# Performance work log

Measured on AMD Instinct MI355X. Metric: run time of the kernel, lower is better.

## Reference

```python
import jax
import jax.numpy as jnp
from jax import lax
import numpy as np

D_MODEL = 1024
BATCH = 16
SEQ = 256
DEPTH = 4
DEC_BATCH = 4
DEC_SEQ = 2048
PAST_LEN = 256

GRID_W = 64
N_MIXERS = 3
N_POOL = len(range(0, DEPTH, N_MIXERS))
N_MLA = len(range(1, DEPTH, N_MIXERS))
N_NA = len(range(2, DEPTH, N_MIXERS))

POOL_WINDOWS = (2, 4, 8, 16)
POOL_GROUPS = len(POOL_WINDOWS)
POOL_GROUP_DIM = D_MODEL // POOL_GROUPS

MLA_HEADS = 8
QK_NOPE = 128
QK_ROPE = 64
V_HEAD = 128
Q_LORA = D_MODEL // 2
KV_LORA = D_MODEL // 4
MLA_WIDTH = MLA_HEADS * V_HEAD
MLA_SCALE = (QK_NOPE + QK_ROPE) ** -0.5

NA_HEADS = 16
NA_HEAD_DIM = 64
NA_WIDTH = NA_HEADS * NA_HEAD_DIM
NA_WIN_R = 8
NA_WIN_C = 16
NA_Q_COLS = 16
NA_K_COLS = 2 * NA_WIN_C
NA_SCALE = NA_HEAD_DIM ** -0.5

Q_BLOCK = 128
ROPE_BASE = 10000.0
LN_EPS = 1e-5
RMS_EPS = 1e-6
NEG_INF = -1e30
DEEPNORM_ALPHA = (2 * DEPTH) ** 0.25
DEEPNORM_BETA = (8 * DEPTH) ** -0.25


def layer_norm(x, g, b):
    xf = x.astype(jnp.float32)
    mu = jnp.mean(xf, -1, keepdims=True)
    var = jnp.mean(jnp.square(xf - mu), -1, keepdims=True)
    return ((xf - mu) * lax.rsqrt(var + LN_EPS) * g + b).astype(x.dtype)


def rms_norm(x, g):
    xf = x.astype(jnp.float32)
    return (xf * lax.rsqrt(jnp.mean(xf * xf, -1, keepdims=True) + RMS_EPS) * g).astype(x.dtype)


def adaln(cond, w, b):
    m = jax.nn.silu(cond) @ w + b
    return jnp.split(m[:, None, :], 3, axis=-1)


def axial_rope(x):
    L, dr = x.shape[1], x.shape[-1]
    nf = dr // 4
    inv = ROPE_BASE ** (-jnp.arange(nf, dtype=jnp.float32) / nf)
    t = jnp.arange(L)
    pos = jnp.stack([t // GRID_W, t % GRID_W], -1).astype(jnp.float32)
    ang = pos[:, :, None] * inv
    shape = (1, L) + (1,) * (x.ndim - 3) + (2, nf)
    cos = jnp.cos(ang).reshape(shape)
    sin = jnp.sin(ang).reshape(shape)
    xs = x.astype(jnp.float32).reshape(x.shape[:-1] + (2, 2 * nf))
    x1, x2 = jnp.split(xs, 2, axis=-1)
    out = jnp.concatenate([x1 * cos - x2 * sin, x1 * sin + x2 * cos], -1)
    return out.reshape(x.shape).astype(x.dtype)


def blocked_attention(q, k, v, scale):
    B, Lq, H, dk = q.shape
    nb = Lq // Q_BLOCK
    qb = q.reshape(B, nb, Q_BLOCK, H, dk).transpose(1, 0, 2, 3, 4)

    def one_block(qblk):
        s = jnp.einsum('bqhd,bkhd->bhqk', qblk, k).astype(jnp.float32) * scale
        p = jax.nn.softmax(s, axis=-1)
        return jnp.einsum('bhqk,bkhd->bqhd', p.astype(v.dtype), v)

    o = lax.map(one_block, qb)
    return o.transpose(1, 0, 2, 3, 4).reshape(B, Lq, H, v.shape[-1])


def pool_branch(h, w_in, w_grp, scale, w_out):
    u, z = jnp.split(h @ w_in, 2, axis=-1)
    B, L, _ = u.shape
    ug = u.reshape(B, L, POOL_GROUPS, POOL_GROUP_DIM).astype(jnp.float32)
    csum = jnp.concatenate([jnp.zeros_like(ug[:, :1]), jnp.cumsum(ug, axis=1)], axis=1)
    t = jnp.arange(L)[:, None]
    w = jnp.array(POOL_WINDOWS)[None, :]
    lo = jnp.clip(t - w // 2, 0, L)
    hi = jnp.clip(t + w - w // 2, 0, L)
    gi = jnp.arange(POOL_GROUPS)[None, :]
    win_sum = csum[:, hi, gi] - csum[:, lo, gi]
    cnt = (hi - lo).astype(jnp.float32)[None, :, :, None]
    mixed = (win_sum / cnt - ug).astype(h.dtype)
    mixed = jnp.einsum('blgc,gcd->blgd', mixed, w_grp).reshape(B, L, D_MODEL) * scale
    return (mixed * jax.nn.silu(z)) @ w_out


def mla_inputs(h, w_in, q_norm, w_uq, kv_norm):
    B, L, _ = h.shape
    cq, ckv, kr, z = jnp.split(h @ w_in, [Q_LORA, Q_LORA + KV_LORA, Q_LORA + KV_LORA + QK_ROPE], axis=-1)
    q = (rms_norm(cq, q_norm) @ w_uq).reshape(B, L, MLA_HEADS, QK_NOPE + QK_ROPE)
    return q, rms_norm(ckv, kv_norm), kr, z


def mla_keys_values(ckv, kr, w_ukv):
    B, L, _ = ckv.shape
    kv = (ckv @ w_ukv).reshape(B, L, MLA_HEADS, QK_NOPE + V_HEAD)
    k_nope, v = jnp.split(kv, [QK_NOPE], axis=-1)
    k = jnp.concatenate([k_nope, jnp.broadcast_to(kr[:, :, None, :], (B, L, MLA_HEADS, QK_ROPE))], axis=-1)
    return k, v


def mla_context(h, w_in, q_norm, w_uq, kv_norm, w_ukv, w_out):
    B, L, _ = h.shape
    q, ckv, kr, z = mla_inputs(h, w_in, q_norm, w_uq, kv_norm)
    k, v = mla_keys_values(ckv, kr, w_ukv)
    o = blocked_attention(q, k, v, MLA_SCALE)
    y = (o.reshape(B, L, MLA_WIDTH) * jax.nn.silu(z)) @ w_out
    return y, ckv, kr


def mla_latent(h, ckv_ctx, kr_ctx, w_in, q_norm, w_uq, kv_norm, w_ukv, w_out):
    B, L, _ = h.shape
    q, ckv, kr, z = mla_inputs(h, w_in, q_norm, w_uq, kv_norm)
    q = jnp.concatenate([q[..., :QK_NOPE], axial_rope(q[..., QK_NOPE:])], axis=-1)
    k_ctx, v_ctx = mla_keys_values(ckv_ctx, kr_ctx, w_ukv)
    k_lat, v_lat = mla_keys_values(ckv, axial_rope(kr), w_ukv)
    k = jnp.concatenate([k_ctx, k_lat], axis=1)
    v = jnp.concatenate([v_ctx, v_lat], axis=1)
    o = blocked_attention(q, k, v, MLA_SCALE)
    return (o.reshape(B, L, MLA_WIDTH) * jax.nn.silu(z)) @ w_out


def na_inputs(h, w_in):
    B, L, _ = h.shape
    q, k, v, z = jnp.split(h @ w_in, 4, axis=-1)
    shp = (B, L, NA_HEADS, NA_HEAD_DIM)
    return q.reshape(shp), k.reshape(shp), v.reshape(shp), z


def na_context(h, w_in, w_out):
    B, L, _ = h.shape
    q, k, v, z = na_inputs(h, w_in)
    o = blocked_attention(q, k, v, NA_SCALE)
    y = (o.reshape(B, L, NA_WIDTH) * jax.nn.silu(z)) @ w_out
    return y, k, v


def neighbourhood_attention(q, k, v, k_ctx, v_ctx, rpb):
    B, L, H, dh = q.shape
    rows = L // GRID_W
    kr = min(NA_WIN_R, rows)
    ncb = GRID_W // NA_Q_COLS
    qcols = np.arange(GRID_W).reshape(ncb, NA_Q_COLS)
    cstart = np.clip(qcols - NA_WIN_C // 2, 0, GRID_W - NA_WIN_C)
    bstart = np.clip(np.arange(ncb) * NA_Q_COLS - NA_WIN_C // 2, 0, GRID_W - NA_K_COLS)
    kcols = bstart[:, None] + np.arange(NA_K_COLS)
    col_valid = (kcols[:, None, :] >= cstart[:, :, None]) & (kcols[:, None, :] < cstart[:, :, None] + NA_WIN_C)
    dc_idx = np.clip(kcols[:, None, :] - qcols[:, :, None] + NA_WIN_C - 1, 0, 2 * NA_WIN_C - 2)
    qg = q.reshape(B, rows, GRID_W, H, dh).transpose(1, 0, 2, 3, 4)
    kg = k.reshape(B, rows, GRID_W, H, dh)
    vg = v.reshape(B, rows, GRID_W, H, dh)
    n_loc = kr * NA_K_COLS

    def row_block(args):
        r, q_r = args
        rs = jnp.clip(r - kr // 2, 0, rows - kr)
        kb = lax.dynamic_slice_in_dim(kg, rs, kr, axis=1)[:, :, kcols]
        vb = lax.dynamic_slice_in_dim(vg, rs, kr, axis=1)[:, :, kcols]
        qb = q_r.reshape(B, ncb, NA_Q_COLS, H, dh)
        s_loc = jnp.einsum('bjqhd,bajkhd->bhjqak', qb, kb).astype(jnp.float32) * NA_SCALE
        dr_idx = rs + jnp.arange(kr) - r + NA_WIN_R - 1
        bias = rpb[:, dr_idx[:, None, None, None], dc_idx[None]]
        s_loc = s_loc + bias.transpose(0, 2, 3, 1, 4)[None].astype(jnp.float32)
        s_loc = jnp.where(col_valid[None, None, :, :, None, :], s_loc, NEG_INF)
        s_loc = s_loc.reshape(B, H, ncb, NA_Q_COLS, n_loc)
        s_ctx = jnp.einsum('bjqhd,bchd->bhjqc', qb, k_ctx).astype(jnp.float32) * NA_SCALE
        p = jax.nn.softmax(jnp.concatenate([s_loc, s_ctx], axis=-1), axis=-1).astype(v.dtype)
        p_loc = p[..., :n_loc].reshape(B, H, ncb, NA_Q_COLS, kr, NA_K_COLS)
        o = jnp.einsum('bhjqak,bajkhd->bjqhd', p_loc, vb) + jnp.einsum('bhjqc,bchd->bjqhd', p[..., n_loc:], v_ctx)
        return o.reshape(B, GRID_W, H, dh)

    o = lax.map(row_block, (jnp.arange(rows), qg))
    return o.transpose(1, 0, 2, 3, 4).reshape(B, L, H * dh)


def na_latent(h, k_ctx, v_ctx, w_in, rpb, w_out):
    q, k, v, z = na_inputs(h, w_in)
    o = neighbourhood_attention(q, k, v, k_ctx, v_ctx, rpb)
    return (o * jax.nn.silu(z)) @ w_out


def setup_inputs(seed: int = 0) -> dict:
    key = jax.random.key(seed)
    ks = jax.random.split(key, 25)
    f32 = jnp.float32
    nrm = lambda k, shape, s=1.0: jax.random.normal(k, shape, f32) * s
    D = D_MODEL
    return {
        'x_prompt': nrm(ks[0], (BATCH, SEQ, D)),
        'x_sample': nrm(ks[1], (DEC_BATCH, DEC_SEQ, D)),
        'cache_mla_ckv': nrm(ks[2], (DEC_BATCH, N_MLA, PAST_LEN, KV_LORA)),
        'cache_mla_krope': nrm(ks[3], (DEC_BATCH, N_MLA, PAST_LEN, QK_ROPE)),
        'cache_na_k': nrm(ks[4], (DEC_BATCH, N_NA, PAST_LEN, NA_HEADS, NA_HEAD_DIM)),
        'cache_na_v': nrm(ks[5], (DEC_BATCH, N_NA, PAST_LEN, NA_HEADS, NA_HEAD_DIM)),
        'c': nrm(ks[6], (DEC_BATCH, D)),
        'c_ctx': nrm(ks[7], (D,)),
        'ada_w': nrm(ks[8], (DEPTH, D, 3 * D), 0.5 * D ** -0.5),
        'ada_b': nrm(ks[9], (DEPTH, 3 * D), 0.02),
        'ln_g': 1.0 + nrm(ks[10], (DEPTH, D), 0.02),
        'ln_b': nrm(ks[11], (DEPTH, D), 0.02),
        'pool_w_in': nrm(ks[12], (N_POOL, D, 2 * D), D ** -0.5),
        'pool_w_grp': nrm(ks[13], (N_POOL, POOL_GROUPS, POOL_GROUP_DIM, POOL_GROUP_DIM), POOL_GROUP_DIM ** -0.5),
        'pool_scale': 1.0 + nrm(ks[14], (N_POOL, D), 0.02),
        'pool_w_out': nrm(ks[15], (N_POOL, D, D), DEEPNORM_BETA * D ** -0.5),
        'mla_w_in': nrm(ks[16], (N_MLA, D, Q_LORA + KV_LORA + QK_ROPE + MLA_WIDTH), D ** -0.5),
        'mla_q_norm': 1.0 + nrm(ks[17], (N_MLA, Q_LORA), 0.02),
        'mla_w_uq': nrm(ks[18], (N_MLA, Q_LORA, MLA_HEADS * (QK_NOPE + QK_ROPE)), Q_LORA ** -0.5),
        'mla_kv_norm': 1.0 + nrm(ks[19], (N_MLA, KV_LORA), 0.02),
        'mla_w_ukv': nrm(ks[20], (N_MLA, KV_LORA, MLA_HEADS * (QK_NOPE + V_HEAD)), KV_LORA ** -0.5),
        'mla_w_out': nrm(ks[21], (N_MLA, MLA_WIDTH, D), DEEPNORM_BETA * MLA_WIDTH ** -0.5),
        'na_w_in': nrm(ks[22], (N_NA, D, 4 * NA_WIDTH), D ** -0.5),
        'na_rpb': nrm(ks[23], (N_NA, NA_HEADS, 2 * NA_WIN_R - 1, 2 * NA_WIN_C - 1), 0.1),
        'na_w_out': nrm(ks[24], (N_NA, NA_WIDTH, D), DEEPNORM_BETA * NA_WIDTH ** -0.5),
    }


def reference(x_prompt, x_sample, cache_mla_ckv, cache_mla_krope, cache_na_k, cache_na_v, c, c_ctx,
              ada_w, ada_b, ln_g, ln_b, pool_w_in, pool_w_grp, pool_scale, pool_w_out,
              mla_w_in, mla_q_norm, mla_w_uq, mla_kv_norm, mla_w_ukv, mla_w_out,
              na_w_in, na_rpb, na_w_out):
    yp = x_prompt
    ys = x_sample
# ... rest of the reference not shown
```

## Files before the change

kernel.hip:

```cpp
#include <hip/hip_runtime.h>
#include <hip/hip_cooperative_groups.h>
#include <stdint.h>
#include <string.h>
#include <stdio.h>
namespace cg = cooperative_groups;

#ifndef MULTI_LAUNCH
#define MULTI_LAUNCH 0
#endif

typedef __attribute__((ext_vector_type(8))) short bf16x8;
typedef __attribute__((ext_vector_type(4))) float f32x4;
typedef __attribute__((ext_vector_type(16))) float f32x16;
typedef __attribute__((ext_vector_type(4))) uint32_t u32x4;
typedef unsigned short u16;
#define DI __device__ __forceinline__
#define MFMA32(a, b, c) __builtin_amdgcn_mfma_f32_32x32x16_bf16((a), (b), (c), 0, 0, 0)
#define MFMA16(a, b, c) __builtin_amdgcn_mfma_f32_16x16x32_bf16((a), (b), (c), 0, 0, 0)

constexpr int TC = 4096, TL = 8192, T = 12288;
constexpr int KVR = 4096 + 4 * 2304;
constexpr float LOG2E = 1.4426950408889634f;
constexpr float ALPHA = 1.681792830507429f;
constexpr float MLA_QS = 0.07216878364870323f * LOG2E;
// ... 40 lines not shown
#define XB_XSUB(j)  (1280 + 64 * (j))
#define XB_XGEN(j)  (2304 + 64 * (j))
#define XB_TOP      3328
#define XB_TOPGEN   3392
#define XCD_BAR_WORDS 3456
#define XB_SPIN_CAP (1u << 22)
#define LAS __attribute__((address_space(3)))
DI unsigned xb_ld(unsigned* p) { return __hip_atomic_load(p, __ATOMIC_RELAXED, __HIP_MEMORY_SCOPE_AGENT); }
DI unsigned xb_add(unsigned* p, unsigned v) { return __hip_atomic_fetch_add(p, v, __ATOMIC_RELAXED, __HIP_MEMORY_SCOPE_AGENT); }
DI unsigned xb_xcc_id() { return (unsigned)__builtin_amdgcn_s_getreg((3 << 11) | 20) & 0xFu; }
#define XB_SPIN(cond, bar) do { unsigned _sp = 0; while (cond) { __builtin_amdgcn_s_sleep(1); \
    if ((++_sp & 255u) == 0u) { if (xb_ld(&(bar)[XB_TMO])) break; if (_sp > XB_SPIN_CAP) { atomicAdd(&(bar)[XB_TMO], 1u); break; } } } } while (0)
struct XcdBarrier { unsigned* bar; unsigned x; unsigned nloc, nx; };
DI XcdBarrier xcd_barrier_post(unsigned* bar) {
  XcdBarrier b; b.bar = bar; b.x = xb_xcc_id(); b.nloc = 0u; b.nx = 0u;
  if (threadIdx.x == 0) (void)xb_add(&bar[XB_XCNT(b.x)], 1u);
  return b;
}
DI void xcd_barrier_complete(unsigned* bar, unsigned x, unsigned& nloc, unsigned& nx) {
  const unsigned G = gridDim.x * gridDim.y * gridDim.z;
  unsigned sum, cnt, mine, sp = 0u;
  for (;;) {
    sum = 0u; cnt = 0u; mine = 0u;
#pragma unroll
    for (unsigned j = 0; j < 16; ++j) { const unsigned c = xb_ld(&bar[XB_XCNT(j)]); sum += c; cnt += (c > 0u) ? 1u : 0u; mine = (j == x) ? c : mine; }
    if (sum == G) break;
    __builtin_amdgcn_s_sleep(1);
    if ((++sp & 255u) == 0u) { if (xb_ld(&bar[XB_TMO])) break; if (sp > XB_SPIN_CAP) { atomicAdd(&bar[XB_TMO], 1u); break; } }
  }
  nloc = mine > 0u ? mine : 1u; nx = cnt > 0u ? cnt : 1u;
}
DI void xcd_barrier(XcdBarrier& b) {
  asm volatile("s_waitcnt vmcnt(0)" ::: "memory");
  __syncthreads();
  unsigned nloc = b.nloc, nx = b.nx;
  if (threadIdx.x == 0) {
    unsigned* bar = b.bar;
    __builtin_amdgcn_s_waitcnt(0);
    if (nloc == 0u) { xcd_barrier_complete(bar, b.x, nloc, nx); }
    const unsigned old = xb_add(&bar[XB_XSUB(b.x)], 1u);
    const unsigned gen = old / nloc;
    if (old + 1u == (gen + 1u) * nloc) {
      __builtin_amdgcn_fence(__ATOMIC_RELEASE, "agent");
      asm volatile("s_waitcnt vmcnt(0)" ::: "memory");
      const unsigned og = xb_add(&bar[XB_TOP], 1u);
      const unsigned tg = og / nx;
      if (og + 1u == (tg + 1u) * nx) xb_add(&bar[XB_TOPGEN], 1u);
      else XB_SPIN(xb_ld(&bar[XB_TOPGEN]) == tg, bar);
      __builtin_amdgcn_fence(__ATOMIC_ACQUIRE, "agent");
      xb_add(&bar[XB_XGEN(b.x)], 1u);
      asm volatile("s_waitcnt vmcnt(0)" ::: "memory");
    } else {
      XB_SPIN(xb_ld(&bar[XB_XGEN(b.x)]) == gen, bar);
      __builtin_amdgcn_fence(__ATOMIC_ACQUIRE, "agent");
      asm volatile("s_waitcnt vmcnt(0)" ::: "memory");
    }
  }
  if (threadIdx.x < 64) { b.nloc = __builtin_amdgcn_readfirstlane(nloc); b.nx = __builtin_amdgcn_readfirstlane(nx); }
  __syncthreads();
}

template <int MI, class Epi, bool STAGED = false>
DI void gemm_tile(const u16* __restrict__ A, int lda, const u16* __restrict__ Bt, int ldb, int K, int m0, int n0, int nout_off,
                  char* smem, const Epi& epi) {
  constexpr int BM = 64 * MI, ASTG = BM * 128, NG = 2 * MI + 4;
  const int tid = threadIdx.x, lane = tid & 63, wid = tid >> 6;
  const int wm = wid >> 1, wn = wid & 1, l31 = lane & 31, lh = lane >> 5;
  char* As = smem;
  char* Bs = smem + 2 * ASTG;
  const int srow = tid >> 3;
  const int scc = ((tid & 7) ^ ((tid >> 4) & 7)) * 8;
  const u16* ag = A + (size_t)(m0 + srow) * lda + scc;
  const u16* bg = Bt + (size_t)(n0 + srow) * ldb + scc;
  LAS char* awr = (LAS char*)(As + wid * 1024);
  LAS char* bwr = (LAS char*)(Bs + wid * 1024);
  f32x16 acc[MI][2];
#pragma unroll
  for (int i = 0; i < MI; i++)
#pragma unroll
    for (int j = 0; j < 2; j++)
#pragma unroll
      for (int r = 0; r < 16; r++) acc[i][j][r] = 0.f;
  const int nk = K >> 6;
  __syncthreads();
#pragma unroll
  for (int t = 0; t < 2; t++) {
#pragma unroll
    for (int i = 0; i < 2 * MI; i++)
      __builtin_amdgcn_global_load_lds((const void*)(ag + (size_t)(32 * i) * lda + t * 64), (LAS void*)(awr + t * ASTG + i * 4096), 16, 0, 0);
#pragma unroll
    for (int i = 0; i < 4; i++)
      __builtin_amdgcn_global_load_lds((const void*)(bg + (size_t)(32 * i) * ldb + t * 64), (LAS void*)(bwr + t * 16384 + i * 4096), 16, 0, 0);
  }
  const int sw = (l31 >> 1) & 7;
  for (int kt = 0; kt < nk; kt++) {
    const int buf = kt & 1;
    if (kt + 1 < nk) asm volatile("s_waitcnt vmcnt(%0)" :: "n"(NG) : "memory");
    else asm volatile("s_waitcnt vmcnt(0)" ::: "memory");
    __builtin_amdgcn_s_barrier();
    const char* as = As + buf * ASTG + (wm * (32 * MI) + l31) * 128;
    const char* bs = Bs + buf * 16384 + (wn * 64 + l31) * 128;
    bf16x8 fa[4][MI], fb[4][2];
#pragma unroll
    for (int ks = 0; ks < 4; ks++) {
      const int co = ((2 * ks + lh) ^ sw) << 4;
      fb[ks][0] = *(const bf16x8*)(bs + co);
      fb[ks][1] = *(const bf16x8*)(bs + 32 * 128 + co);
#pragma unroll
      for (int i = 0; i < MI; i++) fa[ks][i] = *(const bf16x8*)(as + i * 32 * 128 + co);
    }
    asm volatile("s_waitcnt lgkmcnt(0)" ::: "memory");
    __builtin_amdgcn_s_barrier();
    if (kt + 2 < nk) {
#pragma unroll
      for (int i = 0; i < 2 * MI; i++)
        __builtin_amdgcn_global_load_lds((const void*)(ag + (size_t)(32 * i) * lda + (kt + 2) * 64), (LAS void*)(awr + buf * ASTG + i * 4096), 16, 0, 0);
#pragma unroll
      for (int i = 0; i < 4; i++)
        __builtin_amdgcn_global_load_lds((const void*)(bg + (size_t)(32 * i) * ldb + (kt + 2) * 64), (LAS void*)(bwr + buf * 16384 + i * 4096), 16, 0, 0);
    }
#pragma unroll
    for (int ks = 0; ks < 4; ks++)
#pragma unroll
      for (int i = 0; i < MI; i++) {
        acc[i][0] = MFMA32(fb[ks][0], fa[ks][i], acc[i][0]);
        acc[i][1] = MFMA32(fb[ks][1], fa[ks][i], acc[i][1]);
      }
  }
  if constexpr (STAGED) {
    float* stg = (float*)(smem + wid * 8704);
#pragma unroll
    for (int i = 0; i < MI; i++) {
#pragma unroll
      for (int j = 0; j < 2; j++)
#pragma unroll
        for (int g = 0; g < 4; g++) {
          float4 v; v.x = acc[i][j][4 * g]; v.y = acc[i][j][4 * g + 1]; v.z = acc[i][j][4 * g + 2]; v.w = acc[i][j][4 * g + 3];
          *(float4*)(stg + l31 * 68 + j * 32 + 8 * g + 4 * lh) = v;
        }
      asm volatile("s_waitcnt lgkmcnt(0)" ::: "memory");
      __builtin_amdgcn_wave_barrier();
#pragma unroll
      for (int it = 0; it < 8; it++) {
        const int row = it * 4 + (lane >> 4), col = (lane & 15) * 4;
        const float4 v = *(const float4*)(stg + row * 68 + col);
        epi.row4(m0 + wm * (32 * MI) + i * 32 + row, nout_off + n0 + wn * 64 + col, v);
      }
      asm volatile("s_waitcnt lgkmcnt(0)" ::: "memory");
      __builtin_amdgcn_wave_barrier();
    }
  } else {
#pragma unroll
    for (int i = 0; i < MI; i++)
#pragma unroll
      for (int j = 0; j < 2; j++)
        epi(m0 + wm * (32 * MI) + i * 32 + l31, nout_off + n0 + wn * 64 + j * 32, lh, acc[i][j]);
  }
}

DI void rope_pair(float x1, float x2, int i, float pos, float& o1, float& o2) {
  const float inv = exp2f(-(float)i * (13.287712379549449f / 16.f));
  const float ang = pos * inv;
  const float c = __cosf(ang), s = __sinf(ang);
  o1 = x1 * c - x2 * s;
  o2 = x1 * s + x2 * c;
}

struct EpiPoolG1 {
  u16 *U, *SZ;
  DI void operator()(int m, int nb, int lh, const f32x16& a) const {
#pragma unroll
    for (int g = 0; g < 4; g++) {
      const int n = nb + 8 * g + 4 * lh;
      if (nb < 1024) {
        uint2 v; v.x = pk2(a[4 * g], a[4 * g + 1]); v.y = pk2(a[4 * g + 2], a[4 * g + 3]);
        *(uint2*)(U + (size_t)m * 1024 + n) = v;
      } else {
        uint2 v; v.x = pk2(silu(a[4 * g]), silu(a[4 * g + 1])); v.y = pk2(silu(a[4 * g + 2]), silu(a[4 * g + 3]));
        *(uint2*)(SZ + (size_t)m * 1024 + n - 1024) = v;
      }
    }
  }
};
struct EpiPoolG2 {
  u16* PM; const u16* SZ; const float* scale;
  DI void operator()(int m, int nb, int lh, const f32x16& a) const {
#pragma unroll
    for (int g = 0; g < 4; g++) {
      const int n = nb + 8 * g + 4 * lh;
      const uint2 z = *(const uint2*)(SZ + (size_t)m * 1024 + n);
      const float4 sc = *(const float4*)(scale + n);
      uint2 v;
      v.x = pk2(a[4 * g] * sc.x * bf2f((u16)(z.x & 0xffff)), a[4 * g + 1] * sc.y * bf2f((u16)(z.x >> 16)));
      v.y = pk2(a[4 * g + 2] * sc.z * bf2f((u16)(z.y & 0xffff)), a[4 * g + 3] * sc.w * bf2f((u16)(z.y >> 16)));
      *(uint2*)(PM + (size_t)m * 1024 + n) = v;
    }
  }
};
struct EpiG3 {
  u16* GO; const float* mod_layer;
  DI void row4(int m, int n, const float4& a) const {
    const float4 gt = *(const float4*)(mod_layer + cond_of(m) * 3072 + 2048 + n);
    uint2 v; v.x = pk2(gt.x * a.x, gt.y * a.y); v.y = pk2(gt.z * a.z, gt.w * a.w);
    *(uint2*)(GO + (size_t)m * 1024 + n) = v;
  }
  DI void operator()(int m, int nb, int lh, const f32x16& a) const {
    const float* gate = mod_layer + cond_of(m) * 3072 + 2048;
#pragma unroll
    for (int g = 0; g < 4; g++) {
      const int n = nb + 8 * g + 4 * lh;
      const float4 gt = *(const float4*)(gate + n);
      uint2 v; v.x = pk2(gt.x * a[4 * g], gt.y * a[4 * g + 1]); v.y = pk2(gt.z * a[4 * g + 2], gt.w * a[4 * g + 3]);
      *(uint2*)(GO + (size_t)m * 1024 + n) = v;
    }
  }
};
struct EpiMlaG1 {
  float* RAW; u16* KR; u16* SZ; float* st_kr;
  DI void operator()(int m, int nb, int lh, const f32x16& a) const {
    if (nb >= 1856) return;
    if (nb < 768) {
#pragma unroll
      for (int g = 0; g < 4; g++) {
        const int n = nb + 8 * g + 4 * lh;
        float4 r; r.x = a[4 * g]; r.y = a[4 * g + 1]; r.z = a[4 * g + 2]; r.w = a[4 * g + 3];
        *(float4*)(RAW + (size_t)m * 768 + n) = r;
      }
    } else if (nb < 832) {
      const int off = nb - 768;
      const bool lat = m >= TC;
      const int tt = (m - TC) & 2047;
      const float pos = (off == 0) ? (float)(tt >> 6) : (float)(tt & 63);
      const size_t kr = (size_t)kvrow_of(m) * 64 + off;
#pragma unroll
      for (int g = 0; g < 2; g++) {
        float o1[4], o2[4];
#pragma unroll
        for (int e = 0; e < 4; e++) {
          const int i = 8 * g + 4 * lh + e;
          const float x1 = a[4 * g + e], x2 = a[4 * (g + 2) + e];
          if (lat) rope_pair(x1, x2, i, pos, o1[e], o2[e]); else { o1[e] = x1; o2[e] = x2; }
        }
        const int i0 = 8 * g + 4 * lh;
        if (!lat) {
          float4 r1; r1.x = o1[0]; r1.y = o1[1]; r1.z = o1[2]; r1.w = o1[3];
          float4 r2; r2.x = o2[0]; r2.y = o2[1]; r2.z = o2[2]; r2.w = o2[3];
          *(float4*)(st_kr + (size_t)m * 64 + off + i0) = r1;
          *(float4*)(st_kr + (size_t)m * 64 + off + i0 + 16) = r2;
        }
        uint2 v1; v1.x = pk2(o1[0], o1[1]); v1.y = pk2(o1[2], o1[3]);
        uint2 v2; v2.x = pk2(o2[0], o2[1]); v2.y = pk2(o2[2], o2[3]);
        *(uint2*)(KR + kr + i0) = v1;
        *(uint2*)(KR + kr + i0 + 16) = v2;
      }
    } else {
#pragma unroll
      for (int g = 0; g < 4; g++) {
        const int n = nb + 8 * g + 4 * lh - 832;
        uint2 v; v.x = pk2(silu(a[4 * g]), silu(a[4 * g + 1])); v.y = pk2(silu(a[4 * g + 2]), silu(a[4 * g + 3]));
        *(uint2*)(SZ + (size_t)m * 1024 + n) = v;
      }
    }
  }
};
struct EpiMlaQ {
  u16* Q;
  DI void operator()(int m, int nb, int lh, const f32x16& a) const {
    const int head = nb / 192, off = nb - head * 192;
    u16* qr = Q + (size_t)m * 1536 + nb;
    if (off < 128) {
#pragma unroll
      for (int g = 0; g < 4; g++) {
        uint2 v; v.x = pk2(a[4 * g] * MLA_QS, a[4 * g + 1] * MLA_QS); v.y = pk2(a[4 * g + 2] * MLA_QS, a[4 * g + 3] * MLA_QS);
        *(uint2*)(qr + 8 * g + 4 * lh) = v;
      }
    } else {
      const bool lat = m >= TC;
      const int tt = (m - TC) & 2047;
      const float pos = (off == 128) ? (float)(tt >> 6) : (float)(tt & 63);
#pragma unroll
      for (int g = 0; g < 2; g++) {
        float o1[4], o2[4];
#pragma unroll
        for (int e = 0; e < 4; e++) {
          const int i = 8 * g + 4 * lh + e;
          const float x1 = a[4 * g + e], x2 = a[4 * (g + 2) + e];
          if (lat) rope_pair(x1, x2, i, pos, o1[e], o2[e]); else { o1[e] = x1; o2[e] = x2; }
        }
        const int i0 = 8 * g + 4 * lh;
        uint2 v1; v1.x = pk2(o1[0] * MLA_QS, o1[1] * MLA_QS); v1.y = pk2(o1[2] * MLA_QS, o1[3] * MLA_QS);
        uint2 v2; v2.x = pk2(o2[0] * MLA_QS, o2[1] * MLA_QS); v2.y = pk2(o2[2] * MLA_QS, o2[3] * MLA_QS);
        *(uint2*)(qr + i0) = v1;
        *(uint2*)(qr + i0 + 16) = v2;
      }
    }
  }
};
struct EpiMlaKV {
  u16 *KN, *VT;
  DI void operator()(int m, int nb, int lh, const f32x16& a) const {
    const int head = nb >> 8, off = nb & 255;
    if (off < 128) {
#pragma unroll
      for (int g = 0; g < 4; g++) {
        uint2 v; v.x = pk2(a[4 * g], a[4 * g + 1]); v.y = pk2(a[4 * g + 2], a[4 * g + 3]);
        *(uint2*)(KN + (size_t)m * 1024 + head * 128 + off + 8 * g + 4 * lh) = v;
      }
    } else {
      size_t base; int Lk, key;
      if (m < TC) { base = (size_t)(m >> 8) * (8 * 128 * 256); Lk = 256; key = m & 255; }
      else { const int r2 = m - TC; const int b = r2 / 2304; key = r2 - b * 2304; Lk = 2304; base = (size_t)16 * 8 * 128 * 256 + (size_t)b * (8 * 128 * 2304); }
      u16* vp = VT + base + (size_t)(head * 128 + off - 128) * Lk + perm16(key);
#pragma unroll
      for (int g = 0; g < 4; g++)
#pragma unroll
        for (int e = 0; e < 4; e++) vp[(size_t)(8 * g + 4 * lh + e) * Lk] = f2bf(a[4 * g + e]);
    }
  }
};
struct EpiNaG1 {
  u16 *NQ, *NK, *NVT, *SZ; float *st_k, *st_v;
  DI void operator()(int m, int nb, int lh, const f32x16& a) const {
    if (nb < 1024) {
#pragma unroll
      for (int g = 0; g < 4; g++) {
        uint2 v; v.x = pk2(a[4 * g] * NA_QS, a[4 * g + 1] * NA_QS); v.y = pk2(a[4 * g + 2] * NA_QS, a[4 * g + 3] * NA_QS);
        *(uint2*)(NQ + (size_t)m * 1024 + nb + 8 * g + 4 * lh) = v;
      }
    } else if (nb < 2048) {
      const size_t kr = (size_t)kvrow_of(m) * 1024 + (nb - 1024);
#pragma unroll
      for (int g = 0; g < 4; g++) {
        uint2 v; v.x = pk2(a[4 * g], a[4 * g + 1]); v.y = pk2(a[4 * g + 2], a[4 * g + 3]);
        *(uint2*)(NK + kr + 8 * g + 4 * lh) = v;
        if (m < TC) { float4 r; r.x = a[4 * g]; r.y = a[4 * g + 1]; r.z = a[4 * g + 2]; r.w = a[4 * g + 3];
          *(float4*)(st_k + (size_t)m * 1024 + (nb - 1024) + 8 * g + 4 * lh) = r; }
      }
    } else if (nb < 3072) {
      const int c0 = nb - 2048;
      size_t base; int Lk, key;
      if (m < TC) { base = (size_t)(m >> 8) * (1024 * 256); Lk = 256; key = perm16(m & 255); }
      else { const int b = (m - TC) >> 11; key = 256 + ((m - TC) & 2047); Lk = 2304; base = (size_t)16 * 1024 * 256 + (size_t)b * (1024 * 2304); }
      u16* vp = NVT + base + (size_t)c0 * Lk + key;
#pragma unroll
      for (int g = 0; g < 4; g++) {
#pragma unroll
        for (int e = 0; e < 4; e++) vp[(size_t)(8 * g + 4 * lh + e) * Lk] = f2bf(a[4 * g + e]);
        if (m < TC) { float4 r; r.x = a[4 * g]; r.y = a[4 * g + 1]; r.z = a[4 * g + 2]; r.w = a[4 * g + 3];
          *(float4*)(st_v + (size_t)m * 1024 + c0 + 8 * g + 4 * lh) = r; }
      }
    } else {
#pragma unroll
      for (int g = 0; g < 4; g++) {
        uint2 v; v.x = pk2(silu(a[4 * g]), silu(a[4 * g + 1])); v.y = pk2(silu(a[4 * g + 2]), silu(a[4 * g + 3]));
        *(uint2*)(SZ + (size_t)m * 1024 + (nb - 3072) + 8 * g + 4 * lh) = v;
      }
    }
  }
};

template <int NSA, int NSB, int NDT>
DI void attn_dense_wave(const u16* __restrict__ qrow, const u16* __restrict__ kA, int kAstride, const u16* __restrict__ kB,
                        const u16* __restrict__ vt, int Lk, int nkeys, const u16* __restrict__ szrow, u16* __restrict__ orow) {
  const int lane = threadIdx.x & 63, l31 = lane & 31, lh = lane >> 5;
  bf16x8 qf[NSA + NSB];
#pragma unroll
  for (int s = 0; s < NSA + NSB; s++) qf[s] = *(const bf16x8*)(qrow + s * 16 + lh * 8);
  f32x16 o[NDT];
#pragma unroll
  for (int d = 0; d < NDT; d++)
#pragma unroll
    for (int r = 0; r < 16; r++) o[d][r] = 0.f;
  float m = -1e30f, l = 0.f;
  for (int k0 = 0; k0 < nkeys; k0 += 32) {
    f32x16 sa;
#pragma unroll
    for (int r = 0; r < 16; r++) sa[r] = 0.f;
    const u16* kp = kA + (size_t)(k0 + l31) * kAstride + lh * 8;
#pragma unroll
    for (int s = 0; s < NSA; s++) sa = MFMA32(*(const bf16x8*)(kp + s * 16), qf[s], sa);
    if (NSB > 0) {
      const u16* kp2 = kB + (size_t)(k0 + l31) * 64 + lh * 8;
#pragma unroll
      for (int s = 0; s < NSB; s++) sa = MFMA32(*(const bf16x8*)(kp2 + s * 16), qf[NSA + s], sa);
    }
    float mx = sa[0];
#pragma unroll
    for (int r = 1; r < 16; r++) mx = fmaxf(mx, sa[r]);
    mx = fmaxf(mx, __shfl_xor(mx, 32));
    const float mn = fmaxf(m, mx);
    const float alpha = __builtin_amdgcn_exp2f(m - mn);
    m = mn;
    float ps = 0.f;
#pragma unroll
    for (int r = 0; r < 16; r++) { sa[r] = exp2f(sa[r] - mn); ps += sa[r]; }
    l = l * alpha + ps;
#pragma unroll
    for (int d = 0; d < NDT; d++)
#pragma unroll
      for (int r = 0; r < 16; r++) o[d][r] *= alpha;
#pragma unroll
    for (int sp = 0; sp < 2; sp++) {
      u32x4 pw;
      pw[0] = pk2(sa[8 * sp + 0], sa[8 * sp + 1]); pw[1] = pk2(sa[8 * sp + 2], sa[8 * sp + 3]);
// ... 574 lines not shown
      v0[i] = *(const float4*)(xi0 + i * 256 + lane * 4); v1[i] = *(const float4*)(xi1 + i * 256 + lane * 4);
      const uint2 g0 = *(const uint2*)(p.GO + (size_t)row0 * 1024 + i * 256 + lane * 4);
      const uint2 g1 = *(const uint2*)(p.GO + (size_t)r1 * 1024 + i * 256 + lane * 4);
      v0[i].x = ALPHA * v0[i].x + bf2f((u16)(g0.x & 0xffff)); v0[i].y = ALPHA * v0[i].y + bf2f((u16)(g0.x >> 16));
      v0[i].z = ALPHA * v0[i].z + bf2f((u16)(g0.y & 0xffff)); v0[i].w = ALPHA * v0[i].w + bf2f((u16)(g0.y >> 16));
      v1[i].x = ALPHA * v1[i].x + bf2f((u16)(g1.x & 0xffff)); v1[i].y = ALPHA * v1[i].y + bf2f((u16)(g1.x >> 16));
      v1[i].z = ALPHA * v1[i].z + bf2f((u16)(g1.y & 0xffff)); v1[i].w = ALPHA * v1[i].w + bf2f((u16)(g1.y >> 16));
    }
    float s0 = 0.f, s1 = 0.f;
#pragma unroll
    for (int i = 0; i < 4; i++) { s0 += v0[i].x + v0[i].y + v0[i].z + v0[i].w; s1 += v1[i].x + v1[i].y + v1[i].z + v1[i].w; }
    const float mu0 = wave_sum(s0) * (1.f / 1024.f), mu1 = wave_sum(s1) * (1.f / 1024.f);
    float q0 = 0.f, q1 = 0.f;
#pragma unroll
    for (int i = 0; i < 4; i++) {
      v0[i].x -= mu0; v0[i].y -= mu0; v0[i].z -= mu0; v0[i].w -= mu0;
      v1[i].x -= mu1; v1[i].y -= mu1; v1[i].z -= mu1; v1[i].w -= mu1;
      q0 += v0[i].x * v0[i].x + v0[i].y * v0[i].y + v0[i].z * v0[i].z + v0[i].w * v0[i].w;
      q1 += v1[i].x * v1[i].x + v1[i].y * v1[i].y + v1[i].z * v1[i].z + v1[i].w * v1[i].w;
    }
    const float rs0 = rsqrtf(wave_sum(q0) * (1.f / 1024.f) + 1e-5f);
    const float rs1 = rsqrtf(wave_sum(q1) * (1.f / 1024.f) + 1e-5f);
    const float* md0 = p.mod + ((layer + 1) * 5 + cond_of(row0)) * 3072;
    const float* md1 = p.mod + ((layer + 1) * 5 + cond_of(has1 ? row1 : row0)) * 3072;
#pragma unroll
    for (int i = 0; i < 4; i++) {
      const int cc = i * 256 + lane * 4;
      const float4 gg = *(const float4*)(g + cc), be = *(const float4*)(bb + cc);
      float4 y0, y1;
      y0.x = v0[i].x * rs0 * gg.x + be.x; y0.y = v0[i].y * rs0 * gg.y + be.y; y0.z = v0[i].z * rs0 * gg.z + be.z; y0.w = v0[i].w * rs0 * gg.w + be.w;
      y1.x = v1[i].x * rs1 * gg.x + be.x; y1.y = v1[i].y * rs1 * gg.y + be.y; y1.z = v1[i].z * rs1 * gg.z + be.z; y1.w = v1[i].w * rs1 * gg.w + be.w;
      *(float4*)(xr0 + cc) = y0;
      if (has1) *(float4*)(xr1 + cc) = y1;
      if (layer < 3) {
        const float4 sh0 = *(const float4*)(md0 + cc), sc0 = *(const float4*)(md0 + 1024 + cc);
        const float4 sh1 = *(const float4*)(md1 + cc), sc1 = *(const float4*)(md1 + 1024 + cc);
        uint2 h0, h1;
        h0.x = pk2(y0.x * (1.f + sc0.x) + sh0.x, y0.y * (1.f + sc0.y) + sh0.y);
        h0.y = pk2(y0.z * (1.f + sc0.z) + sh0.z, y0.w * (1.f + sc0.w) + sh0.w);
        h1.x = pk2(y1.x * (1.f + sc1.x) + sh1.x, y1.y * (1.f + sc1.y) + sh1.y);
        h1.y = pk2(y1.z * (1.f + sc1.z) + sh1.z, y1.w * (1.f + sc1.w) + sh1.w);
        *(uint2*)(p.H + (size_t)row0 * 1024 + cc) = h0;
        if (has1) *(uint2*)(p.H + (size_t)row1 * 1024 + cc) = h1;
      }
    }
  }
}

DI void ph_mla_norm(const Params& p) {
  const int lane = threadIdx.x & 63, wid = threadIdx.x >> 6;
  for (int row = blockIdx.x * 4 + wid; row < T + 1024; row += gridDim.x * 4) {
    if (row < T) {
      const float* rr = p.RAW + (size_t)row * 768;
      const float4 a0 = *(const float4*)(rr + lane * 8), a1 = *(const float4*)(rr + lane * 8 + 4);
      const float4 k0 = *(const float4*)(rr + 512 + lane * 4);
      float s1 = a0.x * a0.x + a0.y * a0.y + a0.z * a0.z + a0.w * a0.w + a1.x * a1.x + a1.y * a1.y + a1.z * a1.z + a1.w * a1.w;
      float s2 = k0.x * k0.x + k0.y * k0.y + k0.z * k0.z + k0.w * k0.w;
      const float r1 = rsqrtf(wave_sum(s1) * (1.f / 512.f) + 1e-6f);
      const float r2 = rsqrtf(wave_sum(s2) * (1.f / 256.f) + 1e-6f);
      const float4 g0 = *(const float4*)(p.mla_q_norm + lane * 8), g1 = *(const float4*)(p.mla_q_norm + lane * 8 + 4);
      uint4 v;
      v.x = pk2(a0.x * r1 * g0.x, a0.y * r1 * g0.y); v.y = pk2(a0.z * r1 * g0.z, a0.w * r1 * g0.w);
      v.z = pk2(a1.x * r1 * g1.x, a1.y * r1 * g1.y); v.w = pk2(a1.z * r1 * g1.z, a1.w * r1 * g1.w);
      *(uint4*)(p.CQN + (size_t)row * 512 + lane * 8) = v;
      const float4 kg = *(const float4*)(p.mla_kv_norm + lane * 4);
      float4 kn; kn.x = k0.x * r2 * kg.x; kn.y = k0.y * r2 * kg.y; kn.z = k0.z * r2 * kg.z; kn.w = k0.w * r2 * kg.w;
      uint2 kv; kv.x = pk2(kn.x, kn.y); kv.y = pk2(kn.z, kn.w);
      *(uint2*)(p.CKVN + (size_t)kvrow_of(row) * 256 + lane * 4) = kv;
      if (row < TC) *(float4*)(p.out + OUT_CKV + (size_t)row * 256 + lane * 4) = kn;
    } else {
      const int cr = row - T, b = cr >> 8, pp = cr & 255;
      const size_t kvr = (size_t)TC + b * 2304 + pp;
      const float4 k0 = *(const float4*)(p.cache_ckv + (size_t)cr * 256 + lane * 4);
      uint2 kv; kv.x = pk2(k0.x, k0.y); kv.y = pk2(k0.z, k0.w);
      *(uint2*)(p.CKVN + kvr * 256 + lane * 4) = kv;
      p.KR[kvr * 64 + lane] = f2bf(p.cache_kr[(size_t)cr * 64 + lane]);
    }
  }
}

DI void ph_mla_g2(const Params& p, char* smem) {
  EpiMlaQ eq{p.Q};
  EpiMlaKV ekv{p.KN, p.VT};
  const int n1 = 64 * 12, n2 = 104 * 16;
  for (int tile = blockIdx.x; tile < n1 + n2; tile += gridDim.x) {
    if (tile < n1) {
      const int nt = tile / 64, mt = tile - nt * 64;
      gemm_tile<3>(p.CQN, 512, p.Wuq, 512, 512, mt * 192, nt * 128, 0, smem, eq);
    } else {
      const int t2 = tile - n1;
      const int nt = t2 / 104, mt = t2 - nt * 104;
      gemm_tile<2>(p.CKVN, 256, p.Wukv, 256, 256, mt * 128, nt * 128, 0, smem, ekv);
    }
  }
}

DI void ph_mla_attn(const Params& p, char* smem) {
  const int wid = threadIdx.x >> 6, l31 = threadIdx.x & 31;
  for (int u = blockIdx.x; u < 768; u += gridDim.x) {
    int t0, kvrow0, nkeys, Lk, h; size_t vbase;
    if (u < 512) {
      const int xcd = u & 7, slot = u >> 3; const int pair = xcd * 4 + (slot >> 4); const int qb = slot & 15;
      const int b = pair >> 3; h = pair & 7;
      t0 = TC + b * 2048 + qb * 128 + wid * 32; kvrow0 = TC + b * 2304; nkeys = 2304; Lk = 2304;
      vbase = (size_t)16 * 8 * 128 * 256 + (size_t)b * (8 * 128 * 2304) + (size_t)h * 128 * 2304;
    } else {
      const int v = u - 512; const int b = v >> 4; h = (v >> 1) & 7; const int qb = v & 1;
      t0 = b * 256 + qb * 128 + wid * 32; kvrow0 = b * 256; nkeys = 256; Lk = 256;
      vbase = (size_t)b * (8 * 128 * 256) + (size_t)h * 128 * 256;
    }
    const int t = t0 + l31;
    attn_dense_block<8, 4, 4>(smem, p.Q + (size_t)t * 1536 + h * 192, p.KN + (size_t)kvrow0 * 1024 + h * 128, 1024,
                             p.KR + (size_t)kvrow0 * 64, p.VT + vbase, Lk, nkeys,
                             p.SZ + (size_t)t * 1024 + h * 128, p.AO + (size_t)t * 1024 + h * 128);
  }
}

DI void ph_na_g1(const Params& p, char* smem) {
  EpiNaG1 epi{p.NQ, p.NK, p.NVT, p.SZ, p.out + OUT_NAK, p.out + OUT_NAV};
  const int n1 = 64 * 32;
  for (int tile = blockIdx.x; tile < n1 + 64; tile += gridDim.x) {
    if (tile < n1) {
      const int nt = tile / 64, mt = tile - nt * 64;
      gemm_tile<3>(p.H, 1024, p.Wnin, 1024, 1024, mt * 192, nt * 128, 0, smem, epi);
    } else {
      const int ct = tile - n1;
      const int b = ct >> 4, p0 = (ct & 15) * 16;
      const int c4 = threadIdx.x * 4;
      const size_t kvb = (size_t)TC + b * 2304;
      u16* vtb = p.NVT + (size_t)16 * 1024 * 256 + (size_t)b * (1024 * 2304);
      float vv[4][16];
#pragma unroll
      for (int i = 0; i < 16; i++) {
        const size_t src = ((size_t)(b * 256 + p0 + i)) * 1024 + c4;
        const float4 k = *(const float4*)(p.cache_nak + src);
        uint2 kv; kv.x = pk2(k.x, k.y); kv.y = pk2(k.z, k.w);
        *(uint2*)(p.NK + (kvb + p0 + i) * 1024 + c4) = kv;
        const float4 v = *(const float4*)(p.cache_nav + src);
        vv[0][i] = v.x; vv[1][i] = v.y; vv[2][i] = v.z; vv[3][i] = v.w;
      }
#pragma unroll
      for (int e = 0; e < 4; e++) {
        uint4 w0, w1;
        w0.x = pk2(vv[e][0], vv[e][1]); w0.y = pk2(vv[e][2], vv[e][3]); w0.z = pk2(vv[e][4], vv[e][5]); w0.w = pk2(vv[e][6], vv[e][7]);
        w1.x = pk2(vv[e][8], vv[e][9]); w1.y = pk2(vv[e][10], vv[e][11]); w1.z = pk2(vv[e][12], vv[e][13]); w1.w = pk2(vv[e][14], vv[e][15]);
        u16* dp = vtb + (size_t)(c4 + e) * 2304 + p0;
        *(uint4*)dp = w0; *(uint4*)(dp + 8) = w1;
      }
    }
  }
}

DI void ph_na_attn(const Params& p, char* smem) {
  const int wid = threadIdx.x >> 6, l31 = threadIdx.x & 31;
  for (int u = blockIdx.x; u < 1024 + 512; u += gridDim.x) {
    if (u < 1024) {
      const int xcd = u & 7, slot = u >> 3;
      const int pair = xcd * 8 + (slot >> 4), rpair = slot & 15;
      attn_na_block(p, smem, pair >> 4, pair & 15, rpair);
    } else {
      const int v = u - 1024;
      const int b = v >> 5, h = (v >> 1) & 15, qb = v & 1;
      const int t = b * 256 + qb * 128 + wid * 32 + l31;
      attn_dense_block<4, 0, 2>(smem, p.NQ + (size_t)t * 1024 + h * 64, p.NK + (size_t)(b * 256) * 1024 + h * 64, 1024, nullptr,
                               p.NVT + (size_t)b * (1024 * 256) + (size_t)h * 64 * 256, 256, 256,
                               p.SZ + (size_t)t * 1024 + h * 64, p.NAO + (size_t)t * 1024 + h * 64);
    }
  }
}

template <int ph>
DI void run_phase(const Params& p, char* smem) {
  if constexpr (ph == 0) ph_prep(p, smem);
  else if constexpr (ph == 1) ph_h0(p);
  else if constexpr (ph == 2 || ph == 17) {
    constexpr int j = (ph == 2) ? 0 : 1;
    EpiPoolG1 e{p.U, p.SZ};
    gemm_phase(p.H, 1024, p.Wpin + (size_t)j * 2048 * 1024, 1024, 1024, 64, 16, smem, e);
  }
  else if constexpr (ph == 3 || ph == 18) ph_mix(p);
  else if constexpr (ph == 4 || ph == 19) ph_pool_g2(p, (ph == 4) ? 0 : 1, smem);
  else if constexpr (ph == 5) {
    EpiG3 e{p.GO, p.mod};
    gemm_phase_st(p.PM, 1024, p.Wpout, 1024, 1024, 64, 8, smem, e);
  }
  else if constexpr (ph == 20) {
    EpiG3 e{p.GO, p.mod + 3 * 5 * 3072};
    gemm_phase_st(p.PM, 1024, p.Wpout + (size_t)1024 * 1024, 1024, 1024, 64, 8, smem, e);
  }
  else if constexpr (ph == 6) ph_ln(p, 0);
  else if constexpr (ph == 21) ph_ln(p, 3);
  else if constexpr (ph == 7) {
    EpiMlaG1 e{p.RAW, p.KR, p.SZ, p.out + OUT_KR};
    gemm_phase(p.H, 1024, p.Wmin, 1024, 1024, 64, 15, smem, e);
  }
  else if constexpr (ph == 8) ph_mla_norm(p);
  else if constexpr (ph == 9) ph_mla_g2(p, smem);
  else if constexpr (ph == 10) ph_mla_attn(p, smem);
  else if constexpr (ph == 11) {
    EpiG3 e{p.GO, p.mod + 1 * 5 * 3072};
    gemm_phase_st(p.AO, 1024, p.Wmout, 1024, 1024, 64, 8, smem, e);
  }
  else if constexpr (ph == 12) ph_ln(p, 1);
  else if constexpr (ph == 13) ph_na_g1(p, smem);
  else if constexpr (ph == 14) ph_na_attn(p, smem);
  else if constexpr (ph == 15) {
    EpiG3 e{p.GO, p.mod + 2 * 5 * 3072};
// ... 103 lines not shown
```

Measured before the change: 1.097 ms.

## Stage V-transpose epilogues through LDS, rotate K-tile order, rebalance MLA tile schedule

The staged epilogue gains a path that writes transposed V (VT/NVT) through shared memory, so each lane emits contiguous 8-element packed stores along the key dimension instead of scattered 2-byte writes. The MLA KV and NA input GEMMs now use this staged epilogue. The GEMM K-loop start is rotated per tile so that concurrent tiles read different K slices of shared operands, spreading memory channel traffic. The MLA up-projection phase also splits Q and KV tiles with an explicit per-block schedule to balance the tail, at the cost of extra LDS round-trips and more complex index math.

New measurement: 1.091 ms. About the same (-0.6%).

```diff
diff --git a/kernel.hip b/kernel.hip
--- a/kernel.hip
+++ b/kernel.hip
@@ -146,15 +146,16 @@
 #pragma unroll
       for (int r = 0; r < 16; r++) acc[i][j][r] = 0.f;
   const int nk = K >> 6;
+  const int rot = (n0 >> 7) + (m0 >> 6);
   __syncthreads();
 #pragma unroll
   for (int t = 0; t < 2; t++) {
 #pragma unroll
     for (int i = 0; i < 2 * MI; i++)
-      __builtin_amdgcn_global_load_lds((const void*)(ag + (size_t)(32 * i) * lda + t * 64), (LAS void*)(awr + t * ASTG + i * 4096), 16, 0, 0);
+      __builtin_amdgcn_global_load_lds((const void*)(ag + (size_t)(32 * i) * lda + ((t + rot) & (nk - 1)) * 64), (LAS void*)(awr + t * ASTG + i * 4096), 16, 0, 0);
 #pragma unroll
     for (int i = 0; i < 4; i++)
-      __builtin_amdgcn_global_load_lds((const void*)(bg + (size_t)(32 * i) * ldb + t * 64), (LAS void*)(bwr + t * 16384 + i * 4096), 16, 0, 0);
+      __builtin_amdgcn_global_load_lds((const void*)(bg + (size_t)(32 * i) * ldb + ((t + rot) & (nk - 1)) * 64), (LAS void*)(bwr + t * 16384 + i * 4096), 16, 0, 0);
   }
   const int sw = (l31 >> 1) & 7;
   for (int kt = 0; kt < nk; kt++) {
@@ -178,10 +179,10 @@
     if (kt + 2 < nk) {
 #pragma unroll
       for (int i = 0; i < 2 * MI; i++)
-        __builtin_amdgcn_global_load_lds((const void*)(ag + (size_t)(32 * i) * lda + (kt + 2) * 64), (LAS void*)(awr + buf * ASTG + i * 4096), 16, 0, 0);
+        __builtin_amdgcn_global_load_lds((const void*)(ag + (size_t)(32 * i) * lda + ((kt + 2 + rot) & (nk - 1)) * 64), (LAS void*)(awr + buf * ASTG + i * 4096), 16, 0, 0);
 #pragma unroll
       for (int i = 0; i < 4; i++)
-        __builtin_amdgcn_global_load_lds((const void*)(bg + (size_t)(32 * i) * ldb + (kt + 2) * 64), (LAS void*)(bwr + buf * 16384 + i * 4096), 16, 0, 0);
+        __builtin_amdgcn_global_load_lds((const void*)(bg + (size_t)(32 * i) * ldb + ((kt + 2 + rot) & (nk - 1)) * 64), (LAS void*)(bwr + buf * 16384 + i * 4096), 16, 0, 0);
     }
 #pragma unroll
     for (int ks = 0; ks < 4; ks++)
@@ -193,8 +194,10 @@
   }
   if constexpr (STAGED) {
     float* stg = (float*)(smem + wid * 8704);
+    const int nbw = nout_off + n0 + wn * 64;
 #pragma unroll
     for (int i = 0; i < MI; i++) {
+      const int mb = m0 + wm * (32 * MI) + i * 32;
 #pragma unroll
       for (int j = 0; j < 2; j++)
 #pragma unroll
@@ -204,11 +207,37 @@
         }
       asm volatile("s_waitcnt lgkmcnt(0)" ::: "memory");
       __builtin_amdgcn_wave_barrier();
-#pragma unroll
-      for (int it = 0; it < 8; it++) {
-        const int row = it * 4 + (lane >> 4), col = (lane & 15) * 4;
-        const float4 v = *(const float4*)(stg + row * 68 + col);
-        epi.row4(m0 + wm * (32 * MI) + i * 32 + row, nout_off + n0 + wn * 64 + col, v);
+      bool rows = true;
+      if constexpr (Epi::HAS_VT) {
+        if (epi.is_vt(nbw)) {
+          rows = epi.vt_rows(mb);
+          const bool perm = epi.vt_perm(mb);
+#pragma unroll
+          for (int it = 0; it < 4; it++) {
+            const int n = lane, q = it;
+            float v[8];
+            int pos;
+            if (perm) {
+              const int rb = (q >> 1) * 16 + (q & 1) * 4;
+#pragma unroll
+              for (int k = 0; k < 8; k++) v[k] = stg[(rb + (k & 3) + 8 * (k >> 2)) * 68 + n];
+              pos = (q >> 1) * 16 + (q & 1) * 8;
+            } else {
+#pragma unroll
+              for (int k = 0; k < 8; k++) v[k] = stg[(q * 8 + k) * 68 + n];
+              pos = q * 8;
+            }
+            epi.vt8(mb, nbw + n, pos, v);
+          }
+        }
+      }
+      if (rows) {
+#pragma unroll
+        for (int it = 0; it < 8; it++) {
+          const int row = it * 4 + (lane >> 4), col = (lane & 15) * 4;
+          const float4 v = *(const float4*)(stg + row * 68 + col);
+          epi.row4(mb + row, nbw + col, v);
+        }
       }
       asm volatile("s_waitcnt lgkmcnt(0)" ::: "memory");
       __builtin_amdgcn_wave_barrier();
@@ -262,6 +291,7 @@
   }
 };
 struct EpiG3 {
+  static constexpr bool HAS_VT = false;
   u16* GO; const float* mod_layer;
   DI void row4(int m, int n, const float4& a) const {
     const float4 gt = *(const float4*)(mod_layer + cond_of(m) * 3072 + 2048 + n);
@@ -362,6 +392,23 @@
 };
 struct EpiMlaKV {
   u16 *KN, *VT;
+  static constexpr bool HAS_VT = true;
+  DI bool is_vt(int nb) const { return (nb & 255) >= 128; }
+  DI bool vt_perm(int mb) const { return true; }
+  DI bool vt_rows(int mb) const { return false; }
+  DI void row4(int m, int n, const float4& a) const {
+    const int head = n >> 8, off = n & 255;
+    uint2 v; v.x = pk2(a.x, a.y); v.y = pk2(a.z, a.w);
+    *(uint2*)(KN + (size_t)m * 1024 + head * 128 + off) = v;
+  }
+  DI void vt8(int mb, int n, int pos, const float* v) const {
+    const int head = n >> 8, d = (n & 255) - 128;
+    size_t base; int Lk, key0;
+    if (mb < TC) { base = (size_t)(mb >> 8) * (8 * 128 * 256); Lk = 256; key0 = mb & 255; }
+    else { const int r2 = mb - TC; const int b = r2 / 2304; key0 = r2 - b * 2304; Lk = 2304; base = (size_t)16 * 8 * 128 * 256 + (size_t)b * (8 * 128 * 2304); }
+    uint4 w; w.x = pk2(v[0], v[1]); w.y = pk2(v[2], v[3]); w.z = pk2(v[4], v[5]); w.w = pk2(v[6], v[7]);
+    *(uint4*)(VT + base + (size_t)(head * 128 + d) * Lk + key0 + pos) = w;
+  }
   DI void operator()(int m, int nb, int lh, const f32x16& a) const {
     const int head = nb >> 8, off = nb & 255;
     if (off < 128) {
@@ -384,6 +431,33 @@
 };
 struct EpiNaG1 {
   u16 *NQ, *NK, *NVT, *SZ; float *st_k, *st_v;
+  static constexpr bool HAS_VT = true;
+  DI bool is_vt(int nb) const { return nb >= 2048 && nb < 3072; }
+  DI bool vt_perm(int mb) const { return mb < TC; }
+  DI bool vt_rows(int mb) const { return mb < TC; }
+  DI void row4(int m, int n, const float4& a) const {
+    if (n < 1024) {
+      uint2 v; v.x = pk2(a.x * NA_QS, a.y * NA_QS); v.y = pk2(a.z * NA_QS, a.w * NA_QS);
+      *(uint2*)(NQ + (size_t)m * 1024 + n) = v;
+    } else if (n < 2048) {
+      uint2 v; v.x = pk2(a.x, a.y); v.y = pk2(a.z, a.w);
+      *(uint2*)(NK + (size_t)kvrow_of(m) * 1024 + (n - 1024)) = v;
+      if (m < TC) *(float4*)(st_k + (size_t)m * 1024 + (n - 1024)) = a;
+    } else if (n < 3072) {
+      if (m < TC) *(float4*)(st_v + (size_t)m * 1024 + (n - 2048)) = a;
+    } else {
+      uint2 v; v.x = pk2(silu(a.x), silu(a.y)); v.y = pk2(silu(a.z), silu(a.w));
+      *(uint2*)(SZ + (size_t)m * 1024 + (n - 3072)) = v;
+    }
+  }
+  DI void vt8(int mb, int n, int pos, const float* v) const {
+    const int c0 = n - 2048;
+    size_t base; int Lk, key0;
+    if (mb < TC) { base = (size_t)(mb >> 8) * (1024 * 256); Lk = 256; key0 = mb & 255; }
+    else { const int b = (mb - TC) >> 11; key0 = 256 + ((mb - TC) & 2047); Lk = 2304; base = (size_t)16 * 1024 * 256 + (size_t)b * (1024 * 2304); }
+    uint4 w; w.x = pk2(v[0], v[1]); w.y = pk2(v[2], v[3]); w.z = pk2(v[4], v[5]); w.w = pk2(v[6], v[7]);
+    *(uint4*)(NVT + base + (size_t)c0 * Lk + key0 + pos) = w;
+  }
   DI void operator()(int m, int nb, int lh, const f32x16& a) const {
     if (nb < 1024) {
 #pragma unroll
@@ -1124,16 +1198,20 @@
 DI void ph_mla_g2(const Params& p, char* smem) {
   EpiMlaQ eq{p.Q};
   EpiMlaKV ekv{p.KN, p.VT};
-  const int n1 = 64 * 12, n2 = 104 * 16;
-  for (int tile = blockIdx.x; tile < n1 + n2; tile += gridDim.x) {
-    if (tile < n1) {
-      const int nt = tile / 64, mt = tile - nt * 64;
-      gemm_tile<3>(p.CQN, 512, p.Wuq, 512, 512, mt * 192, nt * 128, 0, smem, eq);
-    } else {
-      const int t2 = tile - n1;
-      const int nt = t2 / 104, mt = t2 - nt * 104;
-      gemm_tile<2>(p.CKVN, 256, p.Wukv, 256, 256, mt * 128, nt * 128, 0, smem, ekv);
-    }
+  const int G = gridDim.x, b = blockIdx.x;
+  const int nq = 64 * 12, nkv = 104 * 16;
+  const int nq2 = nq - G > 0 ? nq - G : 0;
+  for (int qt = b; qt < nq; qt += G) {
+    const int nt = qt / 64, mt = qt - nt * 64;
+    gemm_tile<3>(p.CQN, 512, p.Wuq, 512, 512, mt * 192, nt * 128, 0, smem, eq);
+  }
+  int k0, kstep, kend;
+  if (b < nq2) { k0 = b; kstep = nq2; kend = 2 * nq2; }
+  else { k0 = 2 * nq2 + (b - nq2); kstep = G - nq2; kend = nkv; }
+  if (nq2 == 0 || 2 * nq2 > nkv) { k0 = b; kstep = G; kend = nkv; }
+  for (int kt = k0; kt < kend; kt += kstep) {
+    const int nt = kt / 104, mt = kt - nt * 104;
+    gemm_tile<2, EpiMlaKV, true>(p.CKVN, 256, p.Wukv, 256, 256, mt * 128, nt * 128, 0, smem, ekv);
   }
 }
 
@@ -1164,7 +1242,7 @@
   for (int tile = blockIdx.x; tile < n1 + 64; tile += gridDim.x) {
     if (tile < n1) {
       const int nt = tile / 64, mt = tile - nt * 64;
-      gemm_tile<3>(p.H, 1024, p.Wnin, 1024, 1024, mt * 192, nt * 128, 0, smem, epi);
+      gemm_tile<3, EpiNaG1, true>(p.H, 1024, p.Wnin, 1024, 1024, mt * 192, nt * 128, 0, smem, epi);
     } else {
       const int ct = tile - n1;
       const int b = ct >> 4, p0 = (ct & 15) * 16;
```
